# Optimization experiments

Measured on AMD Instinct MI355X. Metric: run time of the kernel, lower is better.

The kernel has to match this reference:

```python
"""Hybrid diffusion / flow-matching backbone: DEPTH layers of a parallel-branch trunk, run for
(i) a context pass over x_prompt and (ii) one denoising step over x_sample, sharing all weights.

Per layer (sandwich RMSNorm + adaLN modulation on both sub-layers):
  h   = RMSNorm_pre(x) * (1 + scale1) + shift1            (c for latents, learned c_ctx for context)
  one combined input projection h @ w_in -> [q | k | v | fourier | u,v | gate_a | gate_f | gate_c]
  A: 2-D neighbourhood attention (8 heads x 128): latent query -> min(8,ROWS) x 16 clamped grid
     window of latent keys + ALL context keys in one softmax, learned per-head 2-D relative bias
     on the window; context query -> all context keys (no position)
  B: Fourier mixing (4 channel groups x 128): Re(2-D DFT over (positions, group channels))
  C: chunked spatial gating (4 groups x 128): u * (W_s RMSNorm(v) + b) in chunks of 128 positions
  merge: sum_i sigmoid(gate_i) * (branch_i @ w_br_i)  (D_MODEL wide), then @ w_out
  x  += gate1 * RMSNorm_post(mixer)
  x  += gate2 * RMSNorm_post(squared-ReLU MLP(RMSNorm_pre(x) * (1 + scale2) + shift2))

Inputs:
  x_prompt (BATCH, SEQ, D_MODEL)               context tokens of new requests
  x_sample (DEC_BATCH, DEC_SEQ, D_MODEL)       noisy latent tokens (grid DEC_SEQ//GRID_W x GRID_W)
  cache_k, cache_v (DEC_BATCH, DEPTH, PAST_LEN, N_HEADS_A, HEAD_DIM)  cached context keys / values
  c (DEC_BATCH, D_MODEL), c_ctx (D_MODEL,)     conditioning vectors
  weights stacked with leading DEPTH dim
Output tuple:
  y_prompt    (BATCH, SEQ, D_MODEL)
  y_sample    (DEC_BATCH, DEC_SEQ, D_MODEL)
  new_cache_k (BATCH, DEPTH, SEQ, N_HEADS_A, HEAD_DIM)
  new_cache_v (BATCH, DEPTH, SEQ, N_HEADS_A, HEAD_DIM)
"""
import math, functools
import jax, jax.numpy as jnp
from jax import lax

D_MODEL = 2048
BATCH = 32
SEQ = 256
DEPTH = 4
DEC_BATCH = 2
DEC_SEQ = 1024
PAST_LEN = 512

GRID_W = 64
HEAD_DIM = 128
N_HEADS_A = 8
W_A = N_HEADS_A * HEAD_DIM
GROUP_DIM = 128
N_GROUPS_F = 4
W_F = N_GROUPS_F * GROUP_DIM
N_GROUPS_C = 4
W_C = N_GROUPS_C * GROUP_DIM
CHUNK = 128
MAX_WIN_R = 8
WIN_C = 16
QBLK = 128
D_FF = 4 * D_MODEL
N_MOD = 6
IN_WIDTH = 3 * W_A + W_F + 2 * W_C + 3 * D_MODEL
RMS_EPS = 1e-6


def _rmsnorm(x, g):
    x32 = x.astype(jnp.float32)
    y = x32 * lax.rsqrt(jnp.mean(x32 * x32, axis=-1, keepdims=True) + RMS_EPS)
    return (y * g.astype(jnp.float32)).astype(x.dtype)


def _context_attention(q, k, v):
    B, S, H, hd = q.shape
    scale = 1.0 / math.sqrt(hd)
    qb = q.reshape(B, S // QBLK, QBLK, H, hd).transpose(1, 0, 2, 3, 4)

    def one_block(qi):
        s = jnp.einsum('bqhd,bkhd->bhqk', qi, k).astype(jnp.float32) * scale
        p = jax.nn.softmax(s, axis=-1).astype(v.dtype)
        return jnp.einsum('bhqk,bkhd->bqhd', p, v)

    o = lax.map(one_block, qb)
    return o.transpose(1, 0, 2, 3, 4).reshape(B, S, H * hd)


def _neighbourhood_attention(q, k, v, ck, cv, rpb):
    B, N, H, hd = q.shape
    rows = N // GRID_W
    win_r = min(MAX_WIN_R, rows)
    scale = 1.0 / math.sqrt(hd)
    r = jnp.arange(rows)
    r_start = jnp.clip(r - win_r // 2, 0, rows - win_r)
    row_idx = r_start[:, None] + jnp.arange(win_r)[None, :]
    qc = jnp.arange(GRID_W)
    c_start = jnp.clip(qc - WIN_C // 2, 0, GRID_W - WIN_C)
    kc = jnp.arange(GRID_W)
    col_valid = (kc[None, :] >= c_start[:, None]) & (kc[None, :] < c_start[:, None] + WIN_C)
    dr = row_idx - r[:, None] + (MAX_WIN_R - 1)
    dc = jnp.clip(kc[None, :] - qc[:, None], -(WIN_C - 1), WIN_C - 1) + (WIN_C - 1)
    bias = rpb[:, dr[:, None, :, None], dc[None, :, None, :]]
    bias = bias.transpose(1, 2, 0, 3, 4).astype(jnp.float32)

    qg = q.reshape(B, rows, GRID_W, H, hd)
    kg = k.reshape(B, rows, GRID_W, H, hd)
    vg = v.reshape(B, rows, GRID_W, H, hd)
    k_rows = kg[:, row_idx]
    v_rows = vg[:, row_idx]

    s_lat = jnp.einsum('brqhd,brikhd->brqhik', qg, k_rows).astype(jnp.float32) * scale + bias[None]
    s_lat = jnp.where(col_valid[None, None, :, None, None, :], s_lat, -jnp.inf)
    s_ctx = jnp.einsum('brqhd,blhd->brqhl', qg, ck).astype(jnp.float32) * scale
    n_lat = win_r * GRID_W
    s = jnp.concatenate([s_lat.reshape(B, rows, GRID_W, H, n_lat), s_ctx], axis=-1)
    p = jax.nn.softmax(s, axis=-1).astype(v.dtype)
    p_lat = p[..., :n_lat].reshape(B, rows, GRID_W, H, win_r, GRID_W)
    p_ctx = p[..., n_lat:]
    o = (jnp.einsum('brqhik,brikhd->brqhd', p_lat, v_rows)
         + jnp.einsum('brqhl,blhd->brqhd', p_ctx, cv))
    return o.reshape(B, N, H * hd)


def _fourier_mix(f):
    B, N, _ = f.shape
    fg = f.reshape(B, N, N_GROUPS_F, GROUP_DIM).astype(jnp.float32)
    y = jnp.fft.fft2(fg, axes=(1, 3), norm='ortho').real
    return y.astype(f.dtype).reshape(B, N, W_F)


def _spatial_gating(uv, g_sgu, w_sp, b_sp):
    B, N, _ = uv.shape
    uv = jax.nn.gelu(uv, approximate=False)
    u, v = jnp.split(uv, 2, axis=-1)
    v = _rmsnorm(v.reshape(B, N, N_GROUPS_C, GROUP_DIM), g_sgu)
    vc = v.reshape(B, N // CHUNK, CHUNK, N_GROUPS_C, GROUP_DIM)
    s = jnp.einsum('gpq,bcqgd->bcpgd', w_sp, vc) + b_sp.T[:, :, None]
    return u * s.reshape(B, N, W_C)


def _layer(x, mod, attend, w_in, w_br_a, w_br_f, w_br_c, w_out, g_sgu, w_sp, b_sp,
           g_pre_mix, g_post_mix, g_pre_mlp, g_post_mlp, w1, w2):
    sh1, sc1, gt1, sh2, sc2, gt2 = jnp.split(mod, N_MOD, axis=-1)
    B, N, _ = x.shape
    h = _rmsnorm(x, g_pre_mix) * (1.0 + sc1) + sh1
    proj = h @ w_in
    splits = (W_A, 2 * W_A, 3 * W_A, 3 * W_A + W_F, 3 * W_A + W_F + 2 * W_C,
              3 * W_A + W_F + 2 * W_C + D_MODEL, 3 * W_A + W_F + 2 * W_C + 2 * D_MODEL)
    q, k, v, f, uv, ga, gf, gc = jnp.split(proj, splits, axis=-1)
    q = q.reshape(B, N, N_HEADS_A, HEAD_DIM)
    k = k.reshape(B, N, N_HEADS_A, HEAD_DIM)
    v = v.reshape(B, N, N_HEADS_A, HEAD_DIM)
    o_a = attend(q, k, v)
    o_f = _fourier_mix(f)
    o_c = _spatial_gating(uv, g_sgu, w_sp, b_sp)
    merged = (jax.nn.sigmoid(ga) * (o_a @ w_br_a)
              + jax.nn.sigmoid(gf) * (o_f @ w_br_f)
              + jax.nn.sigmoid(gc) * (o_c @ w_br_c))
    x = x + gt1 * _rmsnorm(merged @ w_out, g_post_mix)
    h = _rmsnorm(x, g_pre_mlp) * (1.0 + sc2) + sh2
    ff = jnp.square(jax.nn.relu(h @ w1)) @ w2
    x = x + gt2 * _rmsnorm(ff, g_post_mlp)
    return x, k, v


def setup_inputs(seed: int = 0) -> dict:
    key = jax.random.key(seed)
    ks = jax.random.split(key, 32)

    def nrm(k, shape, scale):
        return jax.random.normal(k, shape, jnp.float32) * scale

    def gain(k, shape):
        return 1.0 + 0.02 * jax.random.normal(k, shape, jnp.float32)

    return {
        "x_prompt": nrm(ks[0], (BATCH, SEQ, D_MODEL), 1.0),
        "x_sample": nrm(ks[1], (DEC_BATCH, DEC_SEQ, D_MODEL), 1.0),
        "cache_k": nrm(ks[2], (DEC_BATCH, DEPTH, PAST_LEN, N_HEADS_A, HEAD_DIM), 1.0),
        "cache_v": nrm(ks[3], (DEC_BATCH, DEPTH, PAST_LEN, N_HEADS_A, HEAD_DIM), 1.0),
        "c": nrm(ks[4], (DEC_BATCH, D_MODEL), 1.0),
        "c_ctx": nrm(ks[5], (D_MODEL,), 1.0),
        "w_ada": nrm(ks[6], (DEPTH, D_MODEL, N_MOD * D_MODEL), 0.5 * D_MODEL ** -0.5),
        "b_ada": nrm(ks[7], (DEPTH, N_MOD * D_MODEL), 0.02),
        "g_pre_mix": gain(ks[8], (DEPTH, D_MODEL)),
        "g_post_mix": gain(ks[9], (DEPTH, D_MODEL)),
        "g_pre_mlp": gain(ks[10], (DEPTH, D_MODEL)),
        "g_post_mlp": gain(ks[11], (DEPTH, D_MODEL)),
        "w_in": nrm(ks[12], (DEPTH, D_MODEL, IN_WIDTH), D_MODEL ** -0.5),
        "rpb": nrm(ks[13], (DEPTH, N_HEADS_A, 2 * MAX_WIN_R - 1, 2 * WIN_C - 1), 0.5),
        "g_sgu": gain(ks[14], (DEPTH, N_GROUPS_C, GROUP_DIM)),
        "w_spatial": nrm(ks[15], (DEPTH, N_GROUPS_C, CHUNK, CHUNK), CHUNK ** -0.5),
        "b_spatial": gain(ks[16], (DEPTH, N_GROUPS_C, CHUNK)),
        "w_br_a": nrm(ks[17], (DEPTH, W_A, D_MODEL), W_A ** -0.5),
        "w_br_f": nrm(ks[18], (DEPTH, W_F, D_MODEL), W_F ** -0.5),
        "w_br_c": nrm(ks[19], (DEPTH, W_C, D_MODEL), W_C ** -0.5),
        "w_out": nrm(ks[20], (DEPTH, D_MODEL, D_MODEL), D_MODEL ** -0.5),
        "w_mlp1": nrm(ks[21], (DEPTH, D_MODEL, D_FF), D_MODEL ** -0.5),
        "w_mlp2": nrm(ks[22], (DEPTH, D_FF, D_MODEL), D_FF ** -0.5),
    }


def reference(x_prompt, x_sample, cache_k, cache_v, c, c_ctx, w_ada, b_ada,
              g_pre_mix, g_post_mix, g_pre_mlp, g_post_mlp, w_in, rpb, g_sgu,
              w_spatial, b_spatial, w_br_a, w_br_f, w_br_c, w_out, w_mlp1, w_mlp2):
    y_p = x_prompt
    y_s = x_sample
    silu_ctx = jax.nn.silu(c_ctx)
    silu_c = jax.nn.silu(c)
    new_k, new_v = [], []
    for l in range(DEPTH):
        shared = (w_in[l], w_br_a[l], w_br_f[l], w_br_c[l], w_out[l], g_sgu[l],
                  w_spatial[l], b_spatial[l], g_pre_mix[l], g_post_mix[l],
                  g_pre_mlp[l], g_post_mlp[l], w_mlp1[l], w_mlp2[l])
        mod_ctx = silu_ctx @ w_ada[l] + b_ada[l]
        mod_lat = (silu_c @ w_ada[l] + b_ada[l])[:, None, :]
        y_p, k_l, v_l = _layer(y_p, mod_ctx, _context_attention, *shared)
        new_k.append(k_l)
        new_v.append(v_l)
        attend_lat = functools.partial(_neighbourhood_attention, ck=cache_k[:, l],
                                       cv=cache_v[:, l], rpb=rpb[l])
        y_s, _, _ = _layer(y_s, mod_lat, attend_lat, *shared)
    new_cache_k = jnp.stack(new_k, axis=1)
    new_cache_v = jnp.stack(new_v, axis=1)
    return (y_p, y_s, new_cache_k, new_cache_v)
```

## Files before the change

kernel.hip:

```cpp
#include <hip/hip_runtime.h>
#include <cstdio>
#include <cstdint>

#ifndef MK_PER_PHASE
#define MK_PER_PHASE 0
#endif

#define LAS __attribute__((address_space(3)))
#define GAS __attribute__((address_space(1)))
typedef unsigned short bf16_t;
typedef short bf16x8 __attribute__((ext_vector_type(8)));
typedef short s16x4 __attribute__((ext_vector_type(4)));
typedef float f32x2 __attribute__((ext_vector_type(2)));
typedef float f32x4 __attribute__((ext_vector_type(4)));
typedef float f32x16 __attribute__((ext_vector_type(16)));
typedef unsigned u32x2 __attribute__((ext_vector_type(2)));
typedef unsigned u32x4 __attribute__((ext_vector_type(4)));

constexpr int D = 2048, M_CTX = 8192, M_LAT = 2048, M = M_CTX + M_LAT, DEPTH = 4;
constexpr int IN_W = 10752, D_FF = 8192, P2W = 7680;
constexpr int P2_F = 0, P2_U = 512, P2_V = 1024, P2_GA = 1536, P2_GF = 3584, P2_GC = 5632;
constexpr int OB_A = 0, OB_F = 1024, OB_C = 1536;
constexpr float RMS_EPS = 1e-6f;
constexpr size_t OUT_YS = (size_t)M_CTX * D, OUT_CK = (size_t)M * D, OUT_CV = OUT_CK + (size_t)32 * 4 * 256 * 1024;

constexpr size_t MiB = 1u << 20;
constexpr size_t WS_CTL = 0, CTL_BYTES = MiB;
constexpr size_t SZ_WIN = (size_t)IN_W * D * 2, SZ_WSQ = (size_t)D * D * 2, SZ_W1 = (size_t)D_FF * D * 2;
constexpr size_t WS_WIN = CTL_BYTES;
constexpr size_t WS_WBR = WS_WIN + 4 * SZ_WIN;
constexpr size_t WS_WOUT = WS_WBR + 4 * SZ_WSQ;
constexpr size_t WS_W1 = WS_WOUT + 4 * SZ_WSQ;
constexpr size_t WS_W2 = WS_W1 + 4 * SZ_W1;
constexpr size_t WS_TW256 = WS_W2 + 4 * SZ_W1;
constexpr size_t WS_TW1024 = WS_TW256 + 256 * 512 * 2;
constexpr size_t WS_WF = WS_TW1024 + 1024 * 2048 * 2;
constexpr size_t WS_WSP = WS_WF + 1024 * 512 * 2;
constexpr size_t WS_CK = WS_WSP + 4 * 4 * 128 * 128 * 2;
constexpr size_t WS_CV = WS_CK + (size_t)2 * 4 * 512 * 1024 * 2;
constexpr size_t WS_MOD = WS_CV + (size_t)2 * 4 * 512 * 1024 * 2;
constexpr size_t WS_H = ((WS_MOD + 4 * 3 * 12288 * 4) + 4095) & ~(size_t)4095;
constexpr size_t WS_QKV = WS_H + (size_t)M * D * 2;
constexpr size_t WS_P2 = WS_QKV + (size_t)3 * M * 1024 * 2;
constexpr size_t WS_FF1 = WS_QKV;
constexpr size_t WS_TT = WS_P2 + (size_t)M * P2W * 2;
constexpr size_t WS_TTL = WS_TT + (size_t)32 * 4 * 128 * 512 * 2;
constexpr size_t WS_OBR = WS_TT + (size_t)M * 1024 * 2;
constexpr size_t WS_MRG = WS_OBR + (size_t)M * D * 2;
constexpr size_t WS_T = WS_MRG + (size_t)M * D * 2;
constexpr size_t WS_SLAB = WS_T + (size_t)M_CTX * D * 4;
constexpr size_t WS_MIXB = WS_SLAB + (size_t)4 * M_LAT * D * 4;
constexpr size_t WS_END = WS_MIXB + (size_t)M_CTX * D * 2;
static_assert((size_t)M * D_FF * 2 <= (size_t)3 * M * 1024 * 2 + (size_t)M * P2W * 2, "FF1 overlay fits");
constexpr int CW_BAR = 4096;

constexpr int RING_BYTES = 131072, MISC_OFF = RING_BYTES + 320, LDS_BYTES = 147456;

#define LDS_WAIT() asm volatile("s_waitcnt lgkmcnt(0)" ::: "memory")
#define VM_WAIT() asm volatile("s_waitcnt vmcnt(0)" ::: "memory")

__device__ __forceinline__ unsigned cvt_pk_bf16(float lo, float hi) { unsigned r; asm volatile("v_cvt_pk_bf16_f32 %0, %1, %2" : "=v"(r) : "v"(lo), "v"(hi)); return r; }
__device__ __forceinline__ float bf2f(unsigned short h) { return __uint_as_float((unsigned)h << 16); }
__device__ __forceinline__ float bflo(unsigned w) { return __uint_as_float(w << 16); }
__device__ __forceinline__ float bfhi(unsigned w) { return __uint_as_float(w & 0xffff0000u); }
__device__ __forceinline__ float shx(float v, int o, int lane) { return __int_as_float(__builtin_amdgcn_ds_bpermute((lane ^ o) << 2, __float_as_int(v))); }
__device__ __forceinline__ float wave_sum(float v, int lane) {
#pragma unroll
    for (int o = 1; o < 64; o <<= 1) v += shx(v, o, lane);
    return v;
}

namespace pg8 {
constexpr int BM = 256, BK = 64, HALF = 128, HTB = HALF * BK * 2, STAGE_BYTES = 8 * HTB, NXCD = 8, WGM = 8;
__host__ __device__ __forceinline__ int lds_byte(int r, int c) { const int st = (r >> 4) * 2 + (c >> 5), rr = r & 15, cc = c & 31, ob = rr * 64 + cc * 2; return st * 1024 + (ob ^ (((ob >> 9) & 1) << 5)); }
__host__ __device__ __forceinline__ void stage_rc(int b, int& R, int& C) { const int st = b / 1024, sb = b % 1024, swz = sb ^ (((sb >> 9) & 1) << 5); R = (st >> 1) * 16 + swz / 64; C = (st & 1) * 32 + (swz % 64) / 2; }
__host__ __device__ __forceinline__ int perm32(int rho) { const int n = rho >> 4, i = rho & 15; return 8 * (i >> 2) + 4 * n + (i & 3); }

struct Unit { int pm, pn; const char* a; const char* b; int nt, aux; };
struct Dims { int lda, ldb, K; };

struct TileOrder {
    const char* A; const char* Bt; size_t tA, tB; int nM, nN, nwg, G, c, nt;
    __device__ __forceinline__ void init(const void* A_, size_t lda, const void* Bt_, size_t ldb, int M_, int N_, int K_, int G_, int c_) {
        A = (const char*)A_; Bt = (const char*)Bt_; tA = (size_t)BM * lda * 2; tB = (size_t)BM * ldb * 2; nM = M_ / BM; nN = N_ / BM; nwg = nM * nN; G = G_; c = c_; nt = K_ / BK; }
    __device__ __forceinline__ bool next(int i, Unit& u) const {
        const long L = (long)i * G + c; if (c < 0 || L >= nwg) return false;
        int wgid = (int)L; { const int q = nwg / NXCD, r = nwg % NXCD, xcd = wgid % NXCD, off = wgid / NXCD; wgid = (xcd < r ? xcd * (q + 1) : r * (q + 1) + (xcd - r) * q) + off; }
        const int nig = WGM * nN, gid = wgid / nig, fm = gid * WGM, gsz = (nM - fm) < WGM ? (nM - fm) : WGM;
        u.pm = fm + ((wgid % nig) % gsz); u.pn = (wgid % nig) / gsz; u.a = A + (size_t)u.pm * tA; u.b = Bt + (size_t)u.pn * tB; u.nt = nt; u.aux = 0; return true;
    }
};
struct BatchOrder {
    const char* A; const char* Bt; size_t tA, tB, bB; int nM, nN, nB, G, c, rt0, nt;
    __device__ __forceinline__ bool next(int i, Unit& u) const {
        const long L = (long)i * G + c; if (c < 0 || L >= (long)nB * nM * nN) return false;
        const int b = (int)L / (nM * nN), r = (int)L % (nM * nN), pm = r / nN, pn = r % nN;
        u.a = A + (size_t)pm * tA; u.b = Bt + (size_t)b * bB + (size_t)pn * tB; u.pm = rt0 + b * nM + pm; u.pn = pn; u.nt = nt; u.aux = 0; return true;
    }
};
template <int NSEG, int K1, int K2, int K3> struct BalOrder {
    const char* A; const char* Bt; size_t tA, tB; int c, ntq;
    __device__ __forceinline__ bool next(int i, Unit& u) const {
        const int x = c & 7, s = c >> 3;
        if (i < NSEG) { const int k0 = i == 0 ? 0 : (i == 1 ? K1 : K2), k1 = i == 0 ? K1 : (i == 1 ? K2 : K3);
            u.pm = 4 * x + (s >> 3); u.pn = s & 7; u.a = A + (size_t)u.pm * tA + (size_t)k0 * (BK * 2); u.b = Bt + (size_t)u.pn * tB + (size_t)k0 * (BK * 2); u.nt = k1 - k0; u.aux = i; return true; }
        if (i == NSEG) { const int q = s & 3; u.pm = 32 + x; u.pn = s >> 2; u.a = A + (size_t)u.pm * tA + (size_t)q * ntq * (BK * 2); u.b = Bt + (size_t)u.pn * tB + (size_t)q * ntq * (BK * 2); u.nt = ntq; u.aux = NSEG + q; return true; }
        return false;
    }
};

__device__ __forceinline__ f32x2 gelu_pk(f32x2 v) {
    const f32x2 av = __builtin_elementwise_abs(v), d = av * 0.2316418882f + 1.0f;
    f32x2 t; t.x = __builtin_amdgcn_rcpf(d.x); t.y = __builtin_amdgcn_rcpf(d.y);
    f32x2 q = t * 0.5307027145f + (-0.7265760135f); q = q * t + 0.7107068705f; q = q * t + (-0.142248368f); q = q * t + 0.127414796f; q = q * t;
    const f32x2 s = (v * v) * (-0.72134752044f);
    f32x2 e; e.x = __builtin_amdgcn_exp2f(s.x); e.y = __builtin_amdgcn_exp2f(s.y);
    const f32x2 m = v * (q * e), r = v - m;
    f32x2 o; o.x = v.x < 0.f ? m.x : r.x; o.y = v.y < 0.f ? m.y : r.y; return o;
}
__device__ __forceinline__ float sigmoidf_(float x) { return __builtin_amdgcn_rcpf(1.0f + __builtin_amdgcn_exp2f(-1.4426950408889634f * x)); }

typedef f32x4 Acc[2][2][4][2];
__device__ __forceinline__ u32x4 pack8(f32x4 v0, f32x4 v1) { u32x4 w; w.x = cvt_pk_bf16(v0[0], v0[1]); w.y = cvt_pk_bf16(v0[2], v0[3]); w.z = cvt_pk_bf16(v1[0], v1[1]); w.w = cvt_pk_bf16(v1[2], v1[3]); return w; }

struct EpiProj {
    static constexpr bool PERM = true;
    bf16_t* QKV; bf16_t* P2; float* ck; float* cv;
    __device__ __forceinline__ void operator()(const Acc& acc, const Unit& u, int wr, int wc, int fr, int fq) const {
        const int row0 = u.pm * BM + wr * 64 + fr, colw = wc * 32 + 8 * fq, pn = u.pn;
        if (pn < 12) {
            const int t = pn >> 2, cb = (pn & 3) * 256 + colw;
            bf16_t* base = QKV + (size_t)t * M * 1024 + cb;
            float* cbase = (t == 1 ? ck : cv) + cb;
            const bool wc_ = (t >= 1) && (u.pm < 32);
#pragma unroll
            for (int ai = 0; ai < 2; ++ai)
#pragma unroll
                for (int m = 0; m < 4; ++m) { const int row = row0 + ai * HALF + m * 16;
#pragma unroll
                    for (int bj = 0; bj < 2; ++bj) { const f32x4 v0 = acc[ai][bj][m][0], v1 = acc[ai][bj][m][1];
                        *(u32x4*)(base + (size_t)row * 1024 + bj * HALF) = pack8(v0, v1);
                        if (wc_) { float* cp = cbase + ((size_t)(row >> 8) * 1024 + (row & 255)) * 1024 + bj * HALF; *(f32x4*)cp = v0; *(f32x4*)(cp + 4) = v1; } } }
        } else {
            const int act = pn < 14 ? 0 : (pn < 18 ? 1 : 2);
            bf16_t* base = P2 + (pn - 12) * 256 + colw;
#pragma unroll
            for (int ai = 0; ai < 2; ++ai)
#pragma unroll
                for (int m = 0; m < 4; ++m) { const int row = row0 + ai * HALF + m * 16;
#pragma unroll
                    for (int bj = 0; bj < 2; ++bj) { f32x4 v0 = acc[ai][bj][m][0], v1 = acc[ai][bj][m][1];
                        if (act == 1) { f32x2 a = gelu_pk((f32x2){v0[0], v0[1]}), b = gelu_pk((f32x2){v0[2], v0[3]}), c = gelu_pk((f32x2){v1[0], v1[1]}), d = gelu_pk((f32x2){v1[2], v1[3]});
                            v0 = (f32x4){a.x, a.y, b.x, b.y}; v1 = (f32x4){c.x, c.y, d.x, d.y}; }
                        else if (act == 2) {
#pragma unroll
                            for (int e = 0; e < 4; ++e) { v0[e] = sigmoidf_(v0[e]); v1[e] = sigmoidf_(v1[e]); } }
                        *(u32x4*)(base + (size_t)row * P2W + bj * HALF) = pack8(v0, v1); } }
        }
    }
};
struct EpiTT {
    static constexpr bool PERM = true;
    bf16_t* TTC; bf16_t* TTL;
    __device__ __forceinline__ void operator()(const Acc& acc, const Unit& u, int wr, int wc, int fr, int fq) const {
        const int g = u.pm, tok0 = u.pn * BM + wc * 32 + 8 * fq;
#pragma unroll
        for (int bj = 0; bj < 2; ++bj) { const int tok = tok0 + bj * HALF;
            bf16_t* colp; int rs, js;
            if (tok < M_CTX) { const int b = tok >> 8, n1 = tok & 255; colp = TTC + ((size_t)(b * 4 + g) * 128) * 512 + n1; rs = 512; js = 256; }
            else { const int tl = tok - M_CTX, b = tl >> 10, n1 = tl & 1023; colp = TTL + ((size_t)(b * 4 + g) * 128) * 2048 + n1; rs = 2048; js = 1024; }
#pragma unroll
            for (int ai = 0; ai < 2; ++ai)
#pragma unroll
                for (int m = 0; m < 4; ++m) { const int k2 = wr * 64 + m * 16 + fr;
                    *(u32x4*)(colp + (size_t)k2 * rs + ai * js) = pack8(acc[ai][bj][m][0], acc[ai][bj][m][1]); } }
    }
};
struct EpiFour2 {
    static constexpr bool PERM = true;
    bf16_t* OBR; float scale;
    __device__ __forceinline__ void operator()(const Acc& acc, const Unit& u, int wr, int wc, int fr, int fq) const {
        const int row0 = u.pm * BM + wr * 64 + fr, col0 = OB_F + u.pn * BM + wc * 32 + 8 * fq;
#pragma unroll
        for (int ai = 0; ai < 2; ++ai)
#pragma unroll
            for (int m = 0; m < 4; ++m) { bf16_t* rowp = OBR + (size_t)(row0 + ai * HALF + m * 16) * D + col0;
#pragma unroll
                for (int bj = 0; bj < 2; ++bj) *(u32x4*)(rowp + bj * HALF) = pack8(acc[ai][bj][m][0] * scale, acc[ai][bj][m][1] * scale); }
    }
};
struct EpiBranch {
    static constexpr bool PERM = true;
    const bf16_t* P2; float* T; bf16_t* MRG; float* SLAB;
    __device__ __forceinline__ void operator()(const Acc& acc, const Unit& u, int wr, int wc, int fr, int fq) const {
        const int row0 = u.pm * BM + wr * 64 + fr, col0 = u.pn * BM + wc * 32 + 8 * fq, aux = u.aux;
        const int seg = aux < 3 ? aux : (aux < 5 ? 0 : aux - 4);
        const bf16_t* gate = P2 + (seg == 0 ? P2_GA : (seg == 1 ? P2_GF : P2_GC));
        float* dst = aux < 3 ? T : SLAB + (size_t)(aux - 3) * M_LAT * D - (size_t)M_CTX * D;
#pragma unroll
        for (int ai = 0; ai < 2; ++ai)
#pragma unroll
            for (int m = 0; m < 4; ++m) { const size_t row = (size_t)(row0 + ai * HALF + m * 16);
#pragma unroll
                for (int bj = 0; bj < 2; ++bj) { const int col = col0 + bj * HALF;
                    const u32x4 gw = *(const u32x4*)(gate + row * P2W + col);
                    f32x4 v0 = acc[ai][bj][m][0], v1 = acc[ai][bj][m][1];
                    v0 = v0 * (f32x4){bflo(gw.x), bfhi(gw.x), bflo(gw.y), bfhi(gw.y)}; v1 = v1 * (f32x4){bflo(gw.z), bfhi(gw.z), bflo(gw.w), bfhi(gw.w)};
                    float* tp = dst + row * D + col;
                    if (aux == 1 || aux == 2) { v0 = v0 + *(const f32x4*)tp; v1 = v1 + *(const f32x4*)(tp + 4); }
                    if (aux != 2) { *(f32x4*)tp = v0; *(f32x4*)(tp + 4) = v1; }
                    else *(u32x4*)(MRG + row * D + col) = pack8(v0, v1); } }
    }
};
struct EpiOut {
    static constexpr bool PERM = true;
    bf16_t* MIXB; float* SLAB;
    __device__ __forceinline__ void operator()(const Acc& acc, const Unit& u, int wr, int wc, int fr, int fq) const {
        const int row0 = u.pm * BM + wr * 64 + fr, col0 = u.pn * BM + wc * 32 + 8 * fq, aux = u.aux;
        float* dst = SLAB + (size_t)(aux - 1) * M_LAT * D - (size_t)M_CTX * D;
#pragma unroll
        for (int ai = 0; ai < 2; ++ai)
#pragma unroll
            for (int m = 0; m < 4; ++m) { const size_t row = (size_t)(row0 + ai * HALF + m * 16);
#pragma unroll
                for (int bj = 0; bj < 2; ++bj) { const int col = col0 + bj * HALF;
                    if (aux == 0) *(u32x4*)(MIXB + row * D + col) = pack8(acc[ai][bj][m][0], acc[ai][bj][m][1]);
                    else { float* tp = dst + row * D + col; *(f32x4*)tp = acc[ai][bj][m][0]; *(f32x4*)(tp + 4) = acc[ai][bj][m][1]; } } }
    }
};
struct EpiF32 {
    static constexpr bool PERM = false;
    float* O; int ldc;
    __device__ __forceinline__ void operator()(const Acc& acc, const Unit& u, int wr, int wc, int fr, int fq) const {
        const int row0 = u.pm * BM + wr * 64 + fr, col0 = u.pn * BM + wc * 32 + 4 * fq;
#pragma unroll
        for (int ai = 0; ai < 2; ++ai)
#pragma unroll
            for (int m = 0; m < 4; ++m) { float* rowp = O + (size_t)(row0 + ai * HALF + m * 16) * ldc + col0;
#pragma unroll
                for (int bj = 0; bj < 2; ++bj)
#pragma unroll
                    for (int n = 0; n < 2; ++n) *(f32x4*)(rowp + bj * HALF + n * 16) = acc[ai][bj][m][n]; }
    }
};
struct EpiRelu2 {
    static constexpr bool PERM = true;
    bf16_t* O; int ldc;
    __device__ __forceinline__ void operator()(const Acc& acc, const Unit& u, int wr, int wc, int fr, int fq) const {
        const int row0 = u.pm * BM + wr * 64 + fr, col0 = u.pn * BM + wc * 32 + 8 * fq;
#pragma unroll
        for (int ai = 0; ai < 2; ++ai)
#pragma unroll
            for (int m = 0; m < 4; ++m) { bf16_t* rowp = O + (size_t)(row0 + ai * HALF + m * 16) * ldc + col0;
#pragma unroll
                for (int bj = 0; bj < 2; ++bj) { f32x4 v0 = acc[ai][bj][m][0], v1 = acc[ai][bj][m][1];
#pragma unroll
                    for (int e = 0; e < 4; ++e) { const float a = fmaxf(v0[e], 0.f), b = fmaxf(v1[e], 0.f); v0[e] = a * a; v1[e] = b * b; }
                    *(u32x4*)(rowp + bj * HALF) = pack8(v0, v1); } }
    }
};

template <class Epi, class Sched, bool ALIGN_EPI>
__device__ __forceinline__ void gemm_phase(LAS unsigned char* lds, const Dims g, const Sched& S, const Epi& E) {
    int tid_ = threadIdx.x; asm volatile("" : "+v"(tid_));
    const int tid = tid_, wid = __builtin_amdgcn_readfirstlane(tid >> 6), lane = tid & 63, wr = wid >> 2, wc = wid & 3, fr = lane & 15, fq = lane >> 4;
    unsigned voffA[2], voffB[2];
#pragma unroll
    for (int i = 0; i < 2; ++i) { int R, C; stage_rc(tid * 16 + i * 8192, R, C); const int Rb = Epi::PERM ? ((R & ~31) + perm32(R & 31)) : R;
        voffA[i] = (unsigned)(R * g.lda + C) * 2u; voffB[i] = (unsigned)(Rb * g.ldb + C) * 2u; }
    const size_t kstep = (size_t)(BK * 2);
    const size_t hA = (size_t)HALF * g.lda * 2, hB = (size_t)HALF * g.ldb * 2;
    const unsigned ldsw = (unsigned)wid * 1024u;
    const int aoff = lds_byte(wr * 64 + fr, fq * 8), boff = lds_byte(wc * 32 + fr, fq * 8);
#define PG8_SA(b, h) (((b) * 2 + (h)) * HTB)
#define PG8_SB(b, h) ((4 + (b) * 2 + (h)) * HTB)
#define PG8_STAGE(bufoff, gbase, voff) do { _Pragma("unroll") for (int _i = 0; _i < 2; ++_i) \
        __builtin_amdgcn_global_load_lds((const unsigned*)((const char*)(gbase) + (voff)[_i]), (LAS unsigned*)(lds + (bufoff) + ldsw + _i * 8192), 16, 0, 0); } while (0)
#define PG8_LDA(dst, b, h) do { _Pragma("unroll") for (int m = 0; m < 4; ++m) _Pragma("unroll") for (int k = 0; k < 2; ++k) dst[m][k] = *(const LAS bf16x8*)(lds + PG8_SA(b, h) + aoff + m * 2048 + k * 1024); } while (0)
#define PG8_LDB(dst, b, h) do { _Pragma("unroll") for (int n = 0; n < 2; ++n) _Pragma("unroll") for (int k = 0; k < 2; ++k) dst[n][k] = *(const LAS bf16x8*)(lds + PG8_SB(b, h) + boff + n * 2048 + k * 1024); } while (0)
#define PG8_MMA(ai, bj, At, Bt) do { __builtin_amdgcn_s_setprio(1); _Pragma("unroll") for (int m = 0; m < 4; ++m) _Pragma("unroll") for (int n = 0; n < 2; ++n) _Pragma("unroll") for (int k = 0; k < 2; ++k) \
        acc[ai][bj][m][n] = __builtin_amdgcn_mfma_f32_16x16x32_bf16(Bt[n][k], At[m][k], acc[ai][bj][m][n], 0, 0, 0); __builtin_amdgcn_s_setprio(0); } while (0)
#define PG8_WAIT_V(n) asm volatile("s_waitcnt vmcnt(" #n ")" ::: "memory")
#define PG8_WAIT_L(n) asm volatile("s_waitcnt lgkmcnt(" #n ")" ::: "memory")
#define PG8_BAR __builtin_amdgcn_s_barrier()
#define PG8_SCHED __builtin_amdgcn_sched_barrier(0)
    Unit cur, nxt; int ui = 0;
    if (!S.next(0, cur)) return;
    Acc acc;
#pragma unroll
    for (int a = 0; a < 2; ++a)
#pragma unroll
        for (int b = 0; b < 2; ++b)
#pragma unroll
            for (int m = 0; m < 4; ++m)
// ... 463 lines not shown
    LAS bf16_t* vT = (LAS bf16_t*)F.lds;
    {
        const int pos = F.tid >> 2, d0 = (F.tid & 3) * 32;
        const bf16_t* vp = P2 + (size_t)(row0 + pos) * P2W + P2_V + g * 128 + d0;
        u32x4 w[4];
#pragma unroll
        for (int i = 0; i < 4; ++i) w[i] = ((const u32x4*)vp)[i];
        float v[32];
#pragma unroll
        for (int i = 0; i < 4; ++i)
#pragma unroll
            for (int e = 0; e < 4; ++e) { v[i * 8 + e * 2] = bflo(w[i][e]); v[i * 8 + e * 2 + 1] = bfhi(w[i][e]); }
        float ss = 0.f;
#pragma unroll
        for (int i = 0; i < 32; ++i) ss += v[i] * v[i];
        ss += shx(ss, 1, F.lane); ss += shx(ss, 2, F.lane);
        const float rstd = __builtin_amdgcn_rsqf(ss * (1.0f / 128.0f) + RMS_EPS);
        const float* gs = A->in[I_GSGU] + (l * 4 + g) * 128 + d0;
#pragma unroll
        for (int i = 0; i < 32; ++i) vT[(d0 + i) * 136 + pos] = f2bf(v[i] * rstd * gs[i]);
    }
    __syncthreads();
    {
        const int fr = F.lane & 15, quad = F.lane >> 4, pcol = F.wave * 16 + fr;
        const bf16_t* wp = (const bf16_t*)(A->ws + WS_WSP) + ((size_t)(l * 4 + g) * 128 + pcol) * 128 + quad * 8;
        bf16x8 bfr[4];
#pragma unroll
        for (int kk = 0; kk < 4; ++kk) bfr[kk] = *(const bf16x8*)(wp + kk * 32);
        f32x4 acc[8];
#pragma unroll
        for (int dt = 0; dt < 8; ++dt) { acc[dt] = (f32x4){0.f, 0.f, 0.f, 0.f};
#pragma unroll
            for (int kk = 0; kk < 4; ++kk) { const bf16x8 afr = *(const LAS bf16x8*)(vT + (dt * 16 + fr) * 136 + kk * 32 + quad * 8);
                acc[dt] = __builtin_amdgcn_mfma_f32_16x16x32_bf16(afr, bfr[kk], acc[dt], 0, 0, 0); } }
        const float bias = A->in[I_BSP][(l * 4 + g) * 128 + pcol];
        const bf16_t* up = P2 + (size_t)(row0 + pcol) * P2W + P2_U + g * 128 + quad * 4;
        bf16_t* op = OBR + (size_t)(row0 + pcol) * D + OB_C + g * 128 + quad * 4;
#pragma unroll
        for (int dt = 0; dt < 8; ++dt) { const u32x2 uw = *(const u32x2*)(up + dt * 16);
            u32x2 o; o.x = cvt_pk_bf16(bflo(uw.x) * (acc[dt][0] + bias), bfhi(uw.x) * (acc[dt][1] + bias)); o.y = cvt_pk_bf16(bflo(uw.y) * (acc[dt][2] + bias), bfhi(uw.y) * (acc[dt][3] + bias));
            *(u32x2*)(op + dt * 16) = o; }
    }
    __syncthreads();
}

__global__ void __launch_bounds__(512, 2) fwd(Args args) {
    extern __shared__ __attribute__((aligned(16))) unsigned char lds[];
    Frame F;
    F.lds = (LAS unsigned char*)lds; F.ldsg = (char*)lds;
    refresh(F);
    volatile LAS unsigned* MISC = (volatile LAS unsigned*)(F.lds + MISC_OFF);
    for (int u = F.tid; u < (LDS_BYTES - RING_BYTES) / 4; u += 512) ((LAS unsigned*)(F.lds + RING_BYTES))[u] = 0u;
    __syncthreads();
    const int lo = args.ph_lo, hi = args.ph_hi;
    XcdBarrier bar; bar.bar = (unsigned*)(args.ws + WS_CTL) + CW_BAR; bar.x = 0; bar.st = nullptr;
    if (hi - lo > 1) bar = xcd_barrier_post((unsigned*)(args.ws + WS_CTL) + CW_BAR, MISC + 8);
#define IN(p) (lo <= (p) && (p) < hi)
#define SEAM(p) do { if ((p) + 1 < hi) { XcdBarrier b_ = bar; asm volatile("" : "+s"(b_.bar)); xcd_barrier(b_); } } while (0)

    if (IN(0)) { p0_weights(F); p0_tables(F); p0_mod(F); SEAM(0); }
    if (IN(1)) { p1_norm0(F); SEAM(1); }

    for (int l = 0; l < DEPTH; ++l) {
        const int pb = NPRE + l * NLP;
        if (pb + NLP <= lo || pb >= hi) continue;
        if (IN(pb + 0)) {
            refresh(F); KArgs A = kargs(); unsigned char* ws = A->ws;
            pg8::Dims g{D, D, D}; pg8::TileOrder S; S.init(ws + WS_H, D, ws + WS_WIN + l * SZ_WIN, D, M, IN_W, D, F.G, F.bx);
            pg8::EpiProj E{(bf16_t*)(ws + WS_QKV), (bf16_t*)(ws + WS_P2), A->out + OUT_CK + (size_t)l * 256 * 1024, A->out + OUT_CV + (size_t)l * 256 * 1024};
            pg8::gemm_phase<pg8::EpiProj, pg8::TileOrder, true>(F.lds, g, S, E);
            SEAM(pb + 0);
        }
        if (IN(pb + 1)) {
            refresh(F); KArgs A = kargs(); unsigned char* ws = A->ws;
            pg8::Dims g{512, P2W, 512}; pg8::TileOrder S; S.init(ws + WS_WF, 512, (bf16_t*)(ws + WS_P2) + P2_F, P2W, 1024, M, 512, F.G, F.bx);
            pg8::EpiTT E{(bf16_t*)(ws + WS_TT), (bf16_t*)(ws + WS_TTL)};
            pg8::gemm_phase<pg8::EpiTT, pg8::TileOrder, true>(F.lds, g, S, E);
            SEAM(pb + 1);
        }
        if (IN(pb + 2)) {
            {
                refresh(F); KArgs A = kargs(); unsigned char* ws = A->ws;
                pg8::Dims g{2048, 2048, 2048};
                pg8::BatchOrder S{(const char*)(ws + WS_TW1024), (const char*)(ws + WS_TTL), (size_t)256 * 2048 * 2, (size_t)256 * 2048 * 2, (size_t)512 * 2048 * 2, 4, 2, 2, F.G, F.bx, 32, 32};
                pg8::EpiFour2 E{(bf16_t*)(ws + WS_OBR), 0.00276213586400995f};
                pg8::gemm_phase<pg8::EpiFour2, pg8::BatchOrder, false>(F.lds, g, S, E);
            }
            {
                refresh(F); KArgs A = kargs(); unsigned char* ws = A->ws;
                pg8::Dims g{512, 512, 512};
                pg8::BatchOrder S{(const char*)(ws + WS_TW256), (const char*)(ws + WS_TT), (size_t)256 * 512 * 2, (size_t)256 * 512 * 2, (size_t)512 * 512 * 2, 1, 2, 32, F.G, (F.bx + F.G - 16) % F.G, 0, 8};
                pg8::EpiFour2 E{(bf16_t*)(ws + WS_OBR), 0.005524271728019903f};
                pg8::gemm_phase<pg8::EpiFour2, pg8::BatchOrder, false>(F.lds, g, S, E);
            }
            {
                refresh(F); KArgs A = kargs(); unsigned char* ws = A->ws;
                const bf16_t* QKV = (const bf16_t*)(ws + WS_QKV); bf16_t* OBR = (bf16_t*)(ws + WS_OBR);
                for (int u = F.bx; u < 256; u += F.G) {
                    const int b = u >> 3, h = u & 7;
                    const bf16_t* Qb = QKV + (size_t)(b * 256) * 1024 + h * 128;
                    __syncthreads();
                    att::body<false>(Qb, Qb + (size_t)M * 1024, Qb + (size_t)2 * M * 1024, 4, nullptr, nullptr, 4, OBR + (size_t)(b * 256) * D + OB_A + h * 128, F.ldsg, 0, 0);
                }
            }
            {
                refresh(F); KArgs A = kargs(); unsigned char* ws = A->ws;
                const bf16_t* QKV = (const bf16_t*)(ws + WS_QKV); bf16_t* OBR = (bf16_t*)(ws + WS_OBR);
                for (int u = (F.bx + F.G - 80) % F.G; u < 64; u += F.G) {
                    const int j = u & 3, h = (u >> 2) & 7, b = u >> 5;
                    const int kr0 = j == 0 ? 0 : (j == 1 ? 0 : (j == 2 ? 4 : 8)), nt0 = (j == 0 || j == 3) ? 8 : 12;
                    __syncthreads();
                    { const int t = fresh_tid(); if (t < 465) ((float*)(F.ldsg + att::OFF_RPB))[t] = A->in[I_RPB][(l * 8 + h) * 465 + t] * (1.0f / att::SCALE); }
                    __syncthreads();
                    const size_t r0 = (size_t)M_CTX + b * 1024;
                    const bf16_t* Qb = QKV + (r0 + 256 * j) * 1024 + h * 128;
                    const bf16_t* K0 = QKV + (size_t)M * 1024 + (r0 + kr0 * 64) * 1024 + h * 128;
                    const bf16_t* K1 = (const bf16_t*)(ws + WS_CK) + ((size_t)(b * 4 + l) * 512) * 1024 + h * 128;
                    const bf16_t* V1 = (const bf16_t*)(ws + WS_CV) + ((size_t)(b * 4 + l) * 512) * 1024 + h * 128;
                    att::body<true>(Qb, K0, K0 + (size_t)M * 1024, nt0, K1, V1, nt0 + 8, OBR + (r0 + 256 * j) * D + OB_A + h * 128, F.ldsg, kr0, 4 * j);
                }
                __syncthreads();
            }
            {
                refresh(F); KArgs A = kargs();
                for (int u = F.G - 1 - F.bx; u < 320; u += F.G) sg_unit(F, A, l, u);
            }
            SEAM(pb + 2);
        }
        if (IN(pb + 3)) {
            refresh(F); KArgs A = kargs(); unsigned char* ws = A->ws;
            pg8::Dims g{D, D, D};
            typedef pg8::BalOrder<3, 16, 24, 32> BO3; BO3 S{(const char*)(ws + WS_OBR), (const char*)(ws + WS_WBR + l * SZ_WSQ), (size_t)256 * D * 2, (size_t)256 * D * 2, F.bx, 8};
            pg8::EpiBranch E{(const bf16_t*)(ws + WS_P2), (float*)(ws + WS_T), (bf16_t*)(ws + WS_MRG), (float*)(ws + WS_SLAB)};
            pg8::gemm_phase<pg8::EpiBranch, BO3, false>(F.lds, g, S, E);
            SEAM(pb + 3);
        }
        if (IN(pb + 4)) { merge_latent(F); SEAM(pb + 4); }
        if (IN(pb + 5)) {
            refresh(F); KArgs A = kargs(); unsigned char* ws = A->ws;
            pg8::Dims g{D, D, D};
            typedef pg8::BalOrder<1, 32, 0, 0> BO1; BO1 S{(const char*)(ws + WS_MRG), (const char*)(ws + WS_WOUT + l * SZ_WSQ), (size_t)256 * D * 2, (size_t)256 * D * 2, F.bx, 8};
            pg8::EpiOut E{(bf16_t*)(ws + WS_MIXB), (float*)(ws + WS_SLAB)};
            pg8::gemm_phase<pg8::EpiOut, BO1, false>(F.lds, g, S, E);
            SEAM(pb + 5);
        }
        if (IN(pb + 6)) {
            thin_phase(F, I_GPOSTMIX, l, 2 * D, I_GPREMLP, l, 4 * D, 3 * D);
            SEAM(pb + 6);
        }
        if (IN(pb + 7)) {
            refresh(F); KArgs A = kargs(); unsigned char* ws = A->ws;
            pg8::Dims g{D, D, D}; pg8::TileOrder S; S.init(ws + WS_H, D, ws + WS_W1 + l * SZ_W1, D, M, D_FF, D, F.G, F.bx);
            pg8::EpiRelu2 E{(bf16_t*)(ws + WS_FF1), D_FF}; pg8::gemm_phase<pg8::EpiRelu2, pg8::TileOrder, true>(F.lds, g, S, E);
            SEAM(pb + 7);
        }
        if (IN(pb + 8)) {
            refresh(F); KArgs A = kargs(); unsigned char* ws = A->ws;
            pg8::Dims g{D_FF, D_FF, D_FF};
            typedef pg8::BalOrder<1, 128, 0, 0> BO1; BO1 S{(const char*)(ws + WS_FF1), (const char*)(ws + WS_W2 + l * SZ_W1), (size_t)256 * D_FF * 2, (size_t)256 * D_FF * 2, F.bx, 32};
            pg8::EpiOut E{(bf16_t*)(ws + WS_MIXB), (float*)(ws + WS_SLAB)};
            pg8::gemm_phase<pg8::EpiOut, BO1, false>(F.lds, g, S, E);
            SEAM(pb + 8);
        }
        if (IN(pb + 9)) {
            const bool nx = l + 1 < DEPTH;
            thin_phase(F, I_GPOSTMLP, l, 5 * D, nx ? I_GPREMIX : -1, nx ? l + 1 : l, 1 * D, 0);
            SEAM(pb + 9);
        }
    }
#undef IN
#undef SEAM
}

extern "C" void kernel_launch(void* const* d_in, const int* in_sizes, int n_in, void* d_out, int out_size, void* d_ws, size_t ws_size, hipStream_t stream) {
    static int grid = 0;
    if (grid == 0) {
        if (n_in != 23 || out_size != (int)(OUT_CV + (size_t)32 * 4 * 256 * 1024) || ws_size < WS_END) {
            fprintf(stderr, "kernel_launch: shape mismatch: n_in %d out %d ws %zu (need %zu); nothing launched\n", n_in, out_size, ws_size, (size_t)WS_END); grid = -1; return; }
        int dev = 0, cus = 0, per_cu = 0;
        if (hipGetDevice(&dev) != hipSuccess || hipDeviceGetAttribute(&cus, hipDeviceAttributeMultiprocessorCount, dev) != hipSuccess) { fprintf(stderr, "kernel_launch: device query failed\n"); grid = -1; return; }
        if (hipFuncSetAttribute((const void*)fwd, hipFuncAttributeMaxDynamicSharedMemorySize, LDS_BYTES) != hipSuccess) { fprintf(stderr, "kernel_launch: hipFuncSetAttribute failed\n"); grid = -1; return; }
        if (hipOccupancyMaxActiveBlocksPerMultiprocessor(&per_cu, (const void*)fwd, 512, LDS_BYTES) != hipSuccess || per_cu < 1)
            fprintf(stderr, "kernel_launch: note: occupancy query reports %d workgroups per CU\n", per_cu);
        (void)hipGetLastError();
        if (cus != 256) { fprintf(stderr, "kernel_launch: built for a 256-CU device (got %d); nothing launched\n", cus); grid = -1; return; }
        grid = cus;
    }
    if (grid < 0) return;
    if (hipMemsetAsync((char*)d_ws + WS_CTL, 0, CTL_BYTES, stream) != hipSuccess) { fprintf(stderr, "kernel_launch: memset failed\n"); return; }
    Args a{};
    for (int i = 0; i < 23; ++i) a.in[i] = (const float*)d_in[i];
    a.out = (float*)d_out; a.ws = (unsigned char*)d_ws;
#if MK_PER_PHASE
    for (int p = 0; p < NPH; ++p) { a.ph_lo = p; a.ph_hi = p + 1; hipLaunchKernelGGL(fwd, dim3(grid), dim3(512), LDS_BYTES, stream, a); }
#else
    a.ph_lo = 0; a.ph_hi = NPH; hipLaunchKernelGGL(fwd, dim3(grid), dim3(512), LDS_BYTES, stream, a);
#endif
    const hipError_t le = hipPeekAtLastError();
    if (le != hipSuccess) fprintf(stderr, "kernel_launch: launch failed: %s\n", hipGetErrorName(le));
}
```

Baseline: 6.381 ms.

## Accumulate branch merge in bf16, defer gate sigmoid, and statically partition phase-2 work

```diff
diff --git a/kernel.hip b/kernel.hip
--- a/kernel.hip
+++ b/kernel.hip
@@ -47,8 +47,7 @@
 constexpr size_t WS_TTL = WS_TT + (size_t)32 * 4 * 128 * 512 * 2;
 constexpr size_t WS_OBR = WS_TT + (size_t)M * 1024 * 2;
 constexpr size_t WS_MRG = WS_OBR + (size_t)M * D * 2;
-constexpr size_t WS_T = WS_MRG + (size_t)M * D * 2;
-constexpr size_t WS_SLAB = WS_T + (size_t)M_CTX * D * 4;
+constexpr size_t WS_SLAB = WS_MRG + (size_t)M * D * 2;
 constexpr size_t WS_MIXB = WS_SLAB + (size_t)4 * M_LAT * D * 4;
 constexpr size_t WS_END = WS_MIXB + (size_t)M_CTX * D * 2;
 static_assert((size_t)M * D_FF * 2 <= (size_t)3 * M * 1024 * 2 + (size_t)M * P2W * 2, "FF1 overlay fits");
@@ -142,7 +141,7 @@
                         *(u32x4*)(base + (size_t)row * 1024 + bj * HALF) = pack8(v0, v1);
                         if (wc_) { float* cp = cbase + ((size_t)(row >> 8) * 1024 + (row & 255)) * 1024 + bj * HALF; *(f32x4*)cp = v0; *(f32x4*)(cp + 4) = v1; } } }
         } else {
-            const int act = pn < 14 ? 0 : (pn < 18 ? 1 : 2);
+            const int act = (pn >= 14 && pn < 18) ? 1 : 0;
             bf16_t* base = P2 + (pn - 12) * 256 + colw;
 #pragma unroll
             for (int ai = 0; ai < 2; ++ai)
@@ -152,9 +151,6 @@
                     for (int bj = 0; bj < 2; ++bj) { f32x4 v0 = acc[ai][bj][m][0], v1 = acc[ai][bj][m][1];
                         if (act == 1) { f32x2 a = gelu_pk((f32x2){v0[0], v0[1]}), b = gelu_pk((f32x2){v0[2], v0[3]}), c = gelu_pk((f32x2){v1[0], v1[1]}), d = gelu_pk((f32x2){v1[2], v1[3]});
                             v0 = (f32x4){a.x, a.y, b.x, b.y}; v1 = (f32x4){c.x, c.y, d.x, d.y}; }
-                        else if (act == 2) {
-#pragma unroll
-                            for (int e = 0; e < 4; ++e) { v0[e] = sigmoidf_(v0[e]); v1[e] = sigmoidf_(v1[e]); } }
                         *(u32x4*)(base + (size_t)row * P2W + bj * HALF) = pack8(v0, v1); } }
         }
     }
@@ -191,12 +187,12 @@
 };
 struct EpiBranch {
     static constexpr bool PERM = true;
-    const bf16_t* P2; float* T; bf16_t* MRG; float* SLAB;
+    const bf16_t* P2; bf16_t* MRG; float* SLAB;
     __device__ __forceinline__ void operator()(const Acc& acc, const Unit& u, int wr, int wc, int fr, int fq) const {
         const int row0 = u.pm * BM + wr * 64 + fr, col0 = u.pn * BM + wc * 32 + 8 * fq, aux = u.aux;
         const int seg = aux < 3 ? aux : (aux < 5 ? 0 : aux - 4);
         const bf16_t* gate = P2 + (seg == 0 ? P2_GA : (seg == 1 ? P2_GF : P2_GC));
-        float* dst = aux < 3 ? T : SLAB + (size_t)(aux - 3) * M_LAT * D - (size_t)M_CTX * D;
+        float* dst = SLAB + (size_t)(aux - 3) * M_LAT * D - (size_t)M_CTX * D;
 #pragma unroll
         for (int ai = 0; ai < 2; ++ai)
 #pragma unroll
@@ -204,12 +200,14 @@
 #pragma unroll
                 for (int bj = 0; bj < 2; ++bj) { const int col = col0 + bj * HALF;
                     const u32x4 gw = *(const u32x4*)(gate + row * P2W + col);
+                    bf16_t* mp = MRG + row * D + col;
+                    u32x4 tw = {0u, 0u, 0u, 0u}; if (aux == 1 || aux == 2) tw = *(const u32x4*)mp;
                     f32x4 v0 = acc[ai][bj][m][0], v1 = acc[ai][bj][m][1];
-                    v0 = v0 * (f32x4){bflo(gw.x), bfhi(gw.x), bflo(gw.y), bfhi(gw.y)}; v1 = v1 * (f32x4){bflo(gw.z), bfhi(gw.z), bflo(gw.w), bfhi(gw.w)};
-                    float* tp = dst + row * D + col;
-                    if (aux == 1 || aux == 2) { v0 = v0 + *(const f32x4*)tp; v1 = v1 + *(const f32x4*)(tp + 4); }
-                    if (aux != 2) { *(f32x4*)tp = v0; *(f32x4*)(tp + 4) = v1; }
-                    else *(u32x4*)(MRG + row * D + col) = pack8(v0, v1); } }
+                    v0 = v0 * (f32x4){sigmoidf_(bflo(gw.x)), sigmoidf_(bfhi(gw.x)), sigmoidf_(bflo(gw.y)), sigmoidf_(bfhi(gw.y))};
+                    v1 = v1 * (f32x4){sigmoidf_(bflo(gw.z)), sigmoidf_(bfhi(gw.z)), sigmoidf_(bflo(gw.w)), sigmoidf_(bfhi(gw.w))};
+                    if (aux < 3) { v0 = v0 + (f32x4){bflo(tw.x), bfhi(tw.x), bflo(tw.y), bfhi(tw.y)}; v1 = v1 + (f32x4){bflo(tw.z), bfhi(tw.z), bflo(tw.w), bfhi(tw.w)};
+                        *(u32x4*)mp = pack8(v0, v1); }
+                    else { float* tp = dst + row * D + col; *(f32x4*)tp = v0; *(f32x4*)(tp + 4) = v1; } } }
     }
 };
 struct EpiOut {
@@ -839,22 +837,23 @@
             {
                 refresh(F); KArgs A = kargs(); unsigned char* ws = A->ws;
                 pg8::Dims g{2048, 2048, 2048};
-                pg8::BatchOrder S{(const char*)(ws + WS_TW1024), (const char*)(ws + WS_TTL), (size_t)256 * 2048 * 2, (size_t)256 * 2048 * 2, (size_t)512 * 2048 * 2, 4, 2, 2, F.G, F.bx, 32, 32};
+                pg8::BatchOrder S{(const char*)(ws + WS_TW1024), (const char*)(ws + WS_TTL), (size_t)256 * 2048 * 2, (size_t)256 * 2048 * 2, (size_t)512 * 2048 * 2, 4, 2, 2, F.G, F.bx < 16 ? F.bx : -1, 32, 32};
                 pg8::EpiFour2 E{(bf16_t*)(ws + WS_OBR), 0.00276213586400995f};
-                pg8::gemm_phase<pg8::EpiFour2, pg8::BatchOrder, false>(F.lds, g, S, E);
+                pg8::gemm_phase<pg8::EpiFour2, pg8::BatchOrder, true>(F.lds, g, S, E);
             }
             {
                 refresh(F); KArgs A = kargs(); unsigned char* ws = A->ws;
                 pg8::Dims g{512, 512, 512};
-                pg8::BatchOrder S{(const char*)(ws + WS_TW256), (const char*)(ws + WS_TT), (size_t)256 * 512 * 2, (size_t)256 * 512 * 2, (size_t)512 * 512 * 2, 1, 2, 32, F.G, (F.bx + F.G - 16) % F.G, 0, 8};
+                pg8::BatchOrder S{(const char*)(ws + WS_TW256), (const char*)(ws + WS_TT), (size_t)256 * 512 * 2, (size_t)256 * 512 * 2, (size_t)512 * 512 * 2, 1, 2, 32, F.G, F.bx >= 192 ? F.bx - 192 : -1, 0, 8};
                 pg8::EpiFour2 E{(bf16_t*)(ws + WS_OBR), 0.005524271728019903f};
-                pg8::gemm_phase<pg8::EpiFour2, pg8::BatchOrder, false>(F.lds, g, S, E);
+                pg8::gemm_phase<pg8::EpiFour2, pg8::BatchOrder, true>(F.lds, g, S, E);
             }
             {
                 refresh(F); KArgs A = kargs(); unsigned char* ws = A->ws;
                 const bf16_t* QKV = (const bf16_t*)(ws + WS_QKV); bf16_t* OBR = (bf16_t*)(ws + WS_OBR);
-                for (int u = F.bx; u < 256; u += F.G) {
-                    const int b = u >> 3, h = u & 7;
+                const int u0 = F.bx < 160 ? 2 * (F.bx - 80) : F.bx, nu = F.bx < 80 ? 0 : (F.bx < 160 ? 2 : 1);
+                for (int k = 0; k < nu; ++k) {
+                    const int u = u0 + k, b = u >> 3, h = u & 7;
                     const bf16_t* Qb = QKV + (size_t)(b * 256) * 1024 + h * 128;
                     __syncthreads();
                     att::body<false>(Qb, Qb + (size_t)M * 1024, Qb + (size_t)2 * M * 1024, 4, nullptr, nullptr, 4, OBR + (size_t)(b * 256) * D + OB_A + h * 128, F.ldsg, 0, 0);
@@ -863,8 +862,8 @@
             {
                 refresh(F); KArgs A = kargs(); unsigned char* ws = A->ws;
                 const bf16_t* QKV = (const bf16_t*)(ws + WS_QKV); bf16_t* OBR = (bf16_t*)(ws + WS_OBR);
-                for (int u = (F.bx + F.G - 80) % F.G; u < 64; u += F.G) {
-                    const int j = u & 3, h = (u >> 2) & 7, b = u >> 5;
+                if (F.bx >= 16 && F.bx < 80) {
+                    const int u = F.bx - 16, j = u & 3, h = (u >> 2) & 7, b = u >> 5;
                     const int kr0 = j == 0 ? 0 : (j == 1 ? 0 : (j == 2 ? 4 : 8)), nt0 = (j == 0 || j == 3) ? 8 : 12;
                     __syncthreads();
                     { const int t = fresh_tid(); if (t < 465) ((float*)(F.ldsg + att::OFF_RPB))[t] = A->in[I_RPB][(l * 8 + h) * 465 + t] * (1.0f / att::SCALE); }
@@ -880,7 +879,8 @@
             }
             {
                 refresh(F); KArgs A = kargs();
-                for (int u = F.G - 1 - F.bx; u < 320; u += F.G) sg_unit(F, A, l, u);
+                const int u0 = F.bx < 160 ? 2 * (F.bx - 80) : 160 + 5 * (F.bx - 160), nu = F.bx < 80 ? 0 : (F.bx < 160 ? 2 : (F.bx < 192 ? 5 : 0));
+                for (int k = 0; k < nu; ++k) sg_unit(F, A, l, u0 + k);
             }
             SEAM(pb + 2);
         }
@@ -888,8 +888,8 @@
             refresh(F); KArgs A = kargs(); unsigned char* ws = A->ws;
             pg8::Dims g{D, D, D};
             typedef pg8::BalOrder<3, 16, 24, 32> BO3; BO3 S{(const char*)(ws + WS_OBR), (const char*)(ws + WS_WBR + l * SZ_WSQ), (size_t)256 * D * 2, (size_t)256 * D * 2, F.bx, 8};
-            pg8::EpiBranch E{(const bf16_t*)(ws + WS_P2), (float*)(ws + WS_T), (bf16_t*)(ws + WS_MRG), (float*)(ws + WS_SLAB)};
-            pg8::gemm_phase<pg8::EpiBranch, BO3, false>(F.lds, g, S, E);
+            pg8::EpiBranch E{(const bf16_t*)(ws + WS_P2), (bf16_t*)(ws + WS_MRG), (float*)(ws + WS_SLAB)};
+            pg8::gemm_phase<pg8::EpiBranch, BO3, true>(F.lds, g, S, E);
             SEAM(pb + 3);
         }
         if (IN(pb + 4)) { merge_latent(F); SEAM(pb + 4); }
@@ -898,7 +898,7 @@
             pg8::Dims g{D, D, D};
             typedef pg8::BalOrder<1, 32, 0, 0> BO1; BO1 S{(const char*)(ws + WS_MRG), (const char*)(ws + WS_WOUT + l * SZ_WSQ), (size_t)256 * D * 2, (size_t)256 * D * 2, F.bx, 8};
             pg8::EpiOut E{(bf16_t*)(ws + WS_MIXB), (float*)(ws + WS_SLAB)};
-            pg8::gemm_phase<pg8::EpiOut, BO1, false>(F.lds, g, S, E);
+            pg8::gemm_phase<pg8::EpiOut, BO1, true>(F.lds, g, S, E);
             SEAM(pb + 5);
         }
         if (IN(pb + 6)) {
@@ -916,7 +916,7 @@
             pg8::Dims g{D_FF, D_FF, D_FF};
             typedef pg8::BalOrder<1, 128, 0, 0> BO1; BO1 S{(const char*)(ws + WS_FF1), (const char*)(ws + WS_W2 + l * SZ_W1), (size_t)256 * D_FF * 2, (size_t)256 * D_FF * 2, F.bx, 32};
             pg8::EpiOut E{(bf16_t*)(ws + WS_MIXB), (float*)(ws + WS_SLAB)};
-            pg8::gemm_phase<pg8::EpiOut, BO1, false>(F.lds, g, S, E);
+            pg8::gemm_phase<pg8::EpiOut, BO1, true>(F.lds, g, S, E);
             SEAM(pb + 8);
         }
         if (IN(pb + 9)) {
```

New measurement: 6.114 ms. 4.2% less time.
